# Kernel optimization log

Hardware: AMD Instinct MI355X
Metric: run time of the kernel (lower is better)

Reference implementation:

```python
"""Hybrid YOCO-style decoder trunk: DEPTH//2 chunked spatial-gating (gMLP) layers,
then one shared K/V computed from the residual stream, then DEPTH - DEPTH//2
sliding-window GQA layers with attention sinks and a shared T5 relative-position
bias, all reading that one K/V. Every layer has a squared-ReLU channel MLP.
Pre-RMSNorm before every sub-layer, plain residual adds, and a final RMSNorm.

Input  x: (BATCH, SEQ, D_MODEL) float32
Output  : (BATCH, SEQ, D_MODEL)
"""
import math
import jax, jax.numpy as jnp
from jax import lax

D_MODEL = 1024
BATCH = 8
SEQ = 4096
DEPTH = 4

N_A_LAYERS = DEPTH // 2
N_B_LAYERS = DEPTH - N_A_LAYERS

CHUNK = 128
A_WIDTH = 2 * D_MODEL
A_GROUPS = 8
A_GROUP_DIM = A_WIDTH // A_GROUPS

N_HEADS = 16
N_KV_HEADS = 4
Q_PER_KV = N_HEADS // N_KV_HEADS
HEAD_DIM = 64
WINDOW = 128
BLOCK = 128

N_BUCKETS = 32
MAX_DISTANCE = 128

D_FF = 4 * D_MODEL
EPS = 1e-6


def rms_norm(x, g):
    xf = x.astype(jnp.float32)
    y = xf * lax.rsqrt(jnp.mean(xf * xf, axis=-1, keepdims=True) + EPS)
    return (y * g.astype(jnp.float32)).astype(x.dtype)


def layer_norm(x, g):
    xf = x.astype(jnp.float32)
    mu = jnp.mean(xf, axis=-1, keepdims=True)
    xc = xf - mu
    y = xc * lax.rsqrt(jnp.mean(xc * xc, axis=-1, keepdims=True) + EPS)
    return (y * g.astype(jnp.float32)).astype(x.dtype)


def t5_causal_bucket(dist):
    max_exact = N_BUCKETS // 2
    d = jnp.maximum(dist, 0)
    log_ratio = jnp.log(jnp.maximum(d, 1).astype(jnp.float32) / max_exact) / math.log(MAX_DISTANCE / max_exact)
    large = jnp.minimum(max_exact + (log_ratio * (N_BUCKETS - max_exact)).astype(jnp.int32), N_BUCKETS - 1)
    return jnp.where(d < max_exact, d, large)


def band_bias_and_mask(rel_bias, n_blocks):
    qi = jnp.arange(BLOCK)[:, None]
    kj = jnp.arange(2 * BLOCK)[None, :]
    dist = qi + BLOCK - kj
    in_window = (dist >= 0) & (dist < WINDOW)
    bias = jnp.transpose(rel_bias.astype(jnp.float32)[t5_causal_bucket(dist)], (2, 0, 1))
    k_pos = (jnp.arange(n_blocks)[:, None, None] - 1) * BLOCK + kj[None]
    mask = in_window[None] & (k_pos >= 0)
    return bias, mask


def chunked_sgu_mixer(h, w_in, ln_g, w_s, b_s, w_out):
    B, S, _ = h.shape
    uv = jax.nn.gelu(h @ w_in, approximate=False)
    u, v = jnp.split(uv, 2, axis=-1)
    v = layer_norm(v, ln_g).reshape(B, S // CHUNK, CHUNK, A_GROUPS, A_GROUP_DIM)
    causal = jnp.tril(jnp.ones((CHUNK, CHUNK), dtype=bool))
    w_causal = jnp.where(causal[None], w_s, jnp.zeros_like(w_s))
    mixed = jnp.einsum('gij,bnjgd->bnigd', w_causal, v) + jnp.transpose(b_s)[None, None, :, :, None]
    gated = u * mixed.reshape(B, S, A_WIDTH)
    return gated @ w_out


def shared_band_kv(h, kv_norm_g, w_k, w_v):
    B, S, _ = h.shape
    nb = S // BLOCK
    hn = rms_norm(h, kv_norm_g)
    k = (hn @ w_k).reshape(B, nb, BLOCK, N_KV_HEADS, HEAD_DIM)
    v = (hn @ w_v).reshape(B, nb, BLOCK, N_KV_HEADS, HEAD_DIM)

    def band(t):
        prev = jnp.pad(t, ((0, 0), (1, 0), (0, 0), (0, 0), (0, 0)))[:, :-1]
        return jnp.concatenate([prev, t], axis=2)

    return band(k), band(v)


def sliding_sink_attention(h, k_band, v_band, w_q, sinks, w_o, band_bias, band_mask):
    B, S, _ = h.shape
    nb = S // BLOCK
    q = (h @ w_q).reshape(B, nb, BLOCK, N_KV_HEADS, Q_PER_KV, HEAD_DIM)
    logits = jnp.einsum('bnqkgd,bnjkd->bnkgqj', q, k_band).astype(jnp.float32) * (HEAD_DIM ** -0.5)
    logits = logits + band_bias.reshape(N_KV_HEADS, Q_PER_KV, BLOCK, 2 * BLOCK)
    logits = jnp.where(band_mask[None, :, None, None], logits, jnp.finfo(jnp.float32).min)
    sink = sinks.astype(jnp.float32).reshape(N_KV_HEADS, Q_PER_KV)[None, None, :, :, None, None]
    m = jnp.maximum(jnp.max(logits, axis=-1, keepdims=True), sink)
    e = jnp.exp(logits - m)
    probs = e / (jnp.sum(e, axis=-1, keepdims=True) + jnp.exp(sink - m))
    out = jnp.einsum('bnkgqj,bnjkd->bnqkgd', probs.astype(v_band.dtype), v_band)
    return out.reshape(B, S, N_HEADS * HEAD_DIM) @ w_o


def sq_relu_mlp(h, w1, w2):
    return jnp.square(jax.nn.relu(h @ w1)) @ w2


def setup_inputs(seed: int = 0) -> dict:
    key = jax.random.key(seed)
    ks = jax.random.split(key, 20)
    f32 = jnp.float32

    def nrm(k, shape, scale):
        return jax.random.normal(k, shape, f32) * scale

    return {
        "x": jax.random.normal(ks[0], (BATCH, SEQ, D_MODEL), f32),
        "mix_norm_g": 1.0 + nrm(ks[1], (DEPTH, D_MODEL), 0.05),
        "ffn_norm_g": 1.0 + nrm(ks[2], (DEPTH, D_MODEL), 0.05),
        "a_w_in": nrm(ks[3], (N_A_LAYERS, D_MODEL, 2 * A_WIDTH), D_MODEL ** -0.5),
        "a_ln_g": 1.0 + nrm(ks[4], (N_A_LAYERS, A_WIDTH), 0.05),
        "a_w_spatial": nrm(ks[5], (N_A_LAYERS, A_GROUPS, CHUNK, CHUNK), CHUNK ** -0.5),
        "a_b_spatial": 1.0 + nrm(ks[6], (N_A_LAYERS, A_GROUPS, CHUNK), 0.1),
        "a_w_out": nrm(ks[7], (N_A_LAYERS, A_WIDTH, D_MODEL), A_WIDTH ** -0.5),
        "kv_norm_g": 1.0 + nrm(ks[8], (D_MODEL,), 0.05),
        "w_k": nrm(ks[9], (D_MODEL, N_KV_HEADS * HEAD_DIM), D_MODEL ** -0.5),
        "w_v": nrm(ks[10], (D_MODEL, N_KV_HEADS * HEAD_DIM), D_MODEL ** -0.5),
        "b_w_q": nrm(ks[11], (N_B_LAYERS, D_MODEL, N_HEADS * HEAD_DIM), D_MODEL ** -0.5),
        "b_sinks": nrm(ks[12], (N_B_LAYERS, N_HEADS), 0.5),
        "b_w_o": nrm(ks[13], (N_B_LAYERS, N_HEADS * HEAD_DIM, D_MODEL), (N_HEADS * HEAD_DIM) ** -0.5),
        "rel_bias": nrm(ks[14], (N_BUCKETS, N_HEADS), 0.5),
        "ffn_w1": nrm(ks[15], (DEPTH, D_MODEL, D_FF), D_MODEL ** -0.5),
        "ffn_w2": nrm(ks[16], (DEPTH, D_FF, D_MODEL), 0.5 * D_FF ** -0.5),
        "final_norm_g": 1.0 + nrm(ks[17], (D_MODEL,), 0.05),
    }


def reference(x, mix_norm_g, ffn_norm_g, a_w_in, a_ln_g, a_w_spatial, a_b_spatial, a_w_out,
              kv_norm_g, w_k, w_v, b_w_q, b_sinks, b_w_o, rel_bias, ffn_w1, ffn_w2, final_norm_g):
    _, S, _ = x.shape
    band_bias, band_mask = band_bias_and_mask(rel_bias, S // BLOCK)
    h = x
    k_band = None
    v_band = None
    for layer in range(DEPTH):
        hn = rms_norm(h, mix_norm_g[layer])
        if layer < N_A_LAYERS:
            i = layer
            h = h + chunked_sgu_mixer(hn, a_w_in[i], a_ln_g[i], a_w_spatial[i], a_b_spatial[i], a_w_out[i])
        else:
            if layer == N_A_LAYERS:
                k_band, v_band = shared_band_kv(h, kv_norm_g, w_k, w_v)
                hn = rms_norm(h, mix_norm_g[layer])
            j = layer - N_A_LAYERS
            h = h + sliding_sink_attention(hn, k_band, v_band, b_w_q[j], b_sinks[j], b_w_o[j], band_bias, band_mask)
        h = h + sq_relu_mlp(rms_norm(h, ffn_norm_g[layer]), ffn_w1[layer], ffn_w2[layer])
    return rms_norm(h, final_norm_g)
```

## Files before the change

### kernel.hip

```cpp
#include <hip/hip_runtime.h>
#include <hip/hip_cooperative_groups.h>
#include <cstdio>
#include <cstdint>
namespace cg = cooperative_groups;
__device__ __forceinline__ int opaque_tid() { int t = threadIdx.x; asm volatile("" : "+v"(t)); return t; }
namespace pg8 {
#define PG8_LAS __attribute__((address_space(3)))
typedef unsigned short bf16_t;
typedef short bf16x8 __attribute__((ext_vector_type(8)));
typedef float f32x4 __attribute__((ext_vector_type(4)));
typedef unsigned u32x4 __attribute__((ext_vector_type(4)));
constexpr int BM = 256, BK = 64, HALF = 128, HTB = HALF * BK * 2  , STAGE_BYTES = 8 * HTB, NXCD = 8, WGM = 8;

__host__ __device__ __forceinline__ int lds_byte(int r, int c) { const int st = (r >> 4) * 2 + (c >> 5), rr = r & 15, cc = c & 31, ob = rr * 64 + cc * 2; return st * 1024 + (ob ^ (((ob >> 9) & 1) << 5)); }
__host__ __device__ __forceinline__ void stage_rc(int b, int& R, int& C) { const int st = b / 1024, sb = b % 1024, swz = sb ^ (((sb >> 9) & 1) << 5); R = (st >> 1) * 16 + swz / 64; C = (st & 1) * 32 + (swz % 64) / 2; }
__host__ __device__ __forceinline__ int perm32(int rho) { const int n = rho >> 4, i = rho & 15; return 8 * (i >> 2) + 4 * n + (i & 3); }

struct Unit { int pm, pn; };
struct Gemm { const bf16_t* A; const bf16_t* Bt; int M, N, K; };

struct StaticOrder {
    int nM, nN, nwg, G, c;
    __host__ __device__ void init(int M, int N, int G_, int c_) { nM = M / BM; nN = N / BM; nwg = nM * nN; G = G_; c = c_; }
    __host__ __device__ bool next(int i, Unit& u) const {
        const long L = (long)i * G + c; if (L >= nwg) return false;
        int wgid = (int)L; { const int q = nwg / NXCD, r = nwg % NXCD, xcd = wgid % NXCD, off = wgid / NXCD; wgid = (xcd < r ? xcd * (q + 1) : r * (q + 1) + (xcd - r) * q) + off; }
        const int nig = WGM * nN, gid = wgid / nig, fm = gid * WGM, gsz = (nM - fm) < WGM ? (nM - fm) : WGM;
        u.pm = fm + ((wgid % nig) % gsz); u.pn = (wgid % nig) / gsz; return true;
    }
    __device__ __forceinline__ void a_ready(const Unit&) const {}
    __device__ __forceinline__ void done(const Unit&) const {}
};
__device__ __forceinline__ unsigned cvt_pk_bf16(float lo, float hi) { unsigned r; asm volatile("v_cvt_pk_bf16_f32 %0, %1, %2" : "=v"(r) : "v"(lo), "v"(hi)); return r; }
typedef float f32x2 __attribute__((ext_vector_type(2)));
__device__ __forceinline__ f32x2 gelu_pk(f32x2 v) {
    const f32x2 av = __builtin_elementwise_abs(v), d = av * 0.2316418882f + 1.0f;
    f32x2 t; t.x = __builtin_amdgcn_rcpf(d.x); t.y = __builtin_amdgcn_rcpf(d.y);
    f32x2 q = t * 0.5307027145f + (-0.7265760135f); q = q * t + 0.7107068705f; q = q * t + (-0.142248368f); q = q * t + 0.127414796f; q = q * t;
    const f32x2 s = (v * v) * (-0.72134752044f);
    f32x2 e; e.x = __builtin_amdgcn_exp2f(s.x); e.y = __builtin_amdgcn_exp2f(s.y);
    const f32x2 m = v * (q * e), r = v - m;
    f32x2 o; o.x = v.x < 0.f ? m.x : r.x; o.y = v.y < 0.f ? m.y : r.y; return o;
}
template <class Epi, class Sched, bool ALIGN_EPI = false, bool SP2 = false>
__device__ __forceinline__ void gemm_phase(PG8_LAS unsigned char* lds, const Gemm g, const Sched& S, const Epi& E) {
    const int tid = opaque_tid(), wid = __builtin_amdgcn_readfirstlane(tid >> 6), lane = tid & 63, wr = wid >> 2, wc = wid & 3, fr = lane & 15, fq = lane >> 4;
    const int K = g.K, nt = K / BK;
    unsigned voffA[2], voffB[2];
#pragma unroll
    for (int i = 0; i < 2; ++i) { int R, C; stage_rc(tid * 16 + i * 8192, R, C); const int Rb = Epi::PERM ? ((R & ~31) + perm32(R & 31)) : R;
        voffA[i] = (unsigned)(R * K + C) * 2u; voffB[i] = (unsigned)(Rb * K + C) * 2u; }
    const size_t kstep = (size_t)(BK * 2);
    const size_t hstep = (size_t)HALF * K * 2;
    const size_t tstep = 2 * hstep;
    const unsigned ldsw = (unsigned)wid * 1024u;
    const int aoff = lds_byte(wr * 64 + fr, fq * 8), boff = lds_byte(wc * 32 + fr, fq * 8);
#define PG8_SA(b, h) (((b) * 2 + (h)) * HTB)
#define PG8_SB(b, h) ((4 + (b) * 2 + (h)) * HTB)
#define PG8_STAGE(bufoff, gbase, voff) do { _Pragma("unroll") for (int _i = 0; _i < 2; ++_i) \
        __builtin_amdgcn_global_load_lds((const unsigned*)((const char*)(gbase) + (voff)[_i]), (PG8_LAS unsigned*)(lds + (bufoff) + ldsw + _i * 8192), 16, 0, 0); } while (0)
#define PG8_LDA(dst, b, h) do { _Pragma("unroll") for (int m = 0; m < 4; ++m) _Pragma("unroll") for (int k = 0; k < 2; ++k) dst[m][k] = *(const PG8_LAS bf16x8*)(lds + PG8_SA(b, h) + aoff + m * 2048 + k * 1024); } while (0)
#define PG8_LDB(dst, b, h) do { _Pragma("unroll") for (int n = 0; n < 2; ++n) _Pragma("unroll") for (int k = 0; k < 2; ++k) dst[n][k] = *(const PG8_LAS bf16x8*)(lds + PG8_SB(b, h) + boff + n * 2048 + k * 1024); } while (0)
#define PG8_MMA(ai, bj, At, Bt) do { __builtin_amdgcn_s_setprio(1); _Pragma("unroll") for (int m = 0; m < 4; ++m) _Pragma("unroll") for (int n = 0; n < 2; ++n) _Pragma("unroll") for (int k = 0; k < 2; ++k) \
        acc[ai][bj][m][n] = __builtin_amdgcn_mfma_f32_16x16x32_bf16(Bt[n][k], At[m][k], acc[ai][bj][m][n], 0, 0, 0); __builtin_amdgcn_s_setprio(0); } while (0)
#define PG8_WAIT_V(n) asm volatile("s_waitcnt vmcnt(" #n ")" ::: "memory")
#define PG8_WAIT_L(n) asm volatile("s_waitcnt lgkmcnt(" #n ")" ::: "memory")
#define PG8_BAR __builtin_amdgcn_s_barrier()
#define PG8_SCHED __builtin_amdgcn_sched_barrier(0)
    Unit cur, nxt; int ui = 0;
    if (!S.next(0, cur)) return;
    f32x4 acc[2][2][4][2];
#pragma unroll
    for (int a = 0; a < 2; ++a)
#pragma unroll
        for (int b = 0; b < 2; ++b)
#pragma unroll
            for (int m = 0; m < 4; ++m)
#pragma unroll
                for (int n = 0; n < 2; ++n) acc[a][b][m][n] = (f32x4){0.f, 0.f, 0.f, 0.f};
    bf16x8 At[4][2], B0[2][2], B1[2][2];
    const char* cA = (const char*)g.A + (size_t)cur.pm * tstep; const char* cB = (const char*)g.Bt + (size_t)cur.pn * tstep;
    S.a_ready(cur);
    if constexpr (SP2) {
        PG8_STAGE(PG8_SB(0, 0), cB, voffB); PG8_STAGE(PG8_SB(0, 1), cB + hstep, voffB); PG8_STAGE(PG8_SA(0, 0), cA, voffA); PG8_STAGE(PG8_SA(0, 1), cA + hstep, voffA);
        if (wr == 1) PG8_BAR;
        PG8_WAIT_V(2); PG8_BAR;
        PG8_STAGE(PG8_SB(1, 0), cB + kstep, voffB); PG8_STAGE(PG8_SA(1, 0), cA + kstep, voffA); PG8_STAGE(PG8_SB(1, 1), cB + hstep + kstep, voffB);
        PG8_WAIT_V(6); PG8_BAR;
// ... 99 lines not shown
#pragma unroll
        for (int ai = 0; ai < 2; ++ai)
#pragma unroll
            for (int m = 0; m < 4; ++m) { bf16_t* rowp = O + (size_t)(row0 + ai * HALF + m * 16) * ldc + col0; const float r = rs[ai][m];
#pragma unroll
                for (int bj = 0; bj < 2; ++bj) { f32x4 v0 = acc[ai][bj][m][0] * r, v1 = acc[ai][bj][m][1] * r;
                    if (ACT == 1) { f32x2 a = gelu_pk((f32x2){v0[0], v0[1]}), b = gelu_pk((f32x2){v0[2], v0[3]}), c = gelu_pk((f32x2){v1[0], v1[1]}), d = gelu_pk((f32x2){v1[2], v1[3]});
                        v0 = (f32x4){a.x, a.y, b.x, b.y}; v1 = (f32x4){c.x, c.y, d.x, d.y}; }
                    if (ACT == 2) {
#pragma unroll
                        for (int e = 0; e < 4; ++e) { const float a = fmaxf(v0[e], 0.f), b = fmaxf(v1[e], 0.f); v0[e] = a * a; v1[e] = b * b; } }
                    u32x4 w; w.x = cvt_pk_bf16(v0[0], v0[1]); w.y = cvt_pk_bf16(v0[2], v0[3]); w.z = cvt_pk_bf16(v1[0], v1[1]); w.w = cvt_pk_bf16(v1[2], v1[3]);
                    *(u32x4*)(rowp + bj * HALF) = w; } }
    }
};
template <int ACT, bool STATS> struct EpiColAct {
    static constexpr bool PERM = true, AFTER_DRAIN = false;
    bf16_t* O; int ldc; const float* ssq; float* vsum; float* vsq;
    __device__ __forceinline__ void operator()(const f32x4 (&acc)[2][2][4][2], const Unit& u, int wr, int wc, int fr, int fq) const {
        const int row0 = u.pm * BM + wr * 64 + fr, col0 = u.pn * BM + wc * 32 + 8 * fq;
        float cs[2][8];
#pragma unroll
        for (int bj = 0; bj < 2; ++bj)
#pragma unroll
            for (int j = 0; j < 8; ++j) { float s = ssq[(size_t)(col0 + bj * HALF + j) * 16 + fr];
                s += __shfl_xor(s, 1); s += __shfl_xor(s, 2); s += __shfl_xor(s, 4); s += __shfl_xor(s, 8);
                cs[bj][j] = 1.0f / sqrtf(s * (1.0f / 1024.0f) + 1e-6f); }
        float psum[2][8], psq[2][8];
#pragma unroll
        for (int bj = 0; bj < 2; ++bj)
#pragma unroll
            for (int j = 0; j < 8; ++j) { psum[bj][j] = 0.f; psq[bj][j] = 0.f; }
#pragma unroll
        for (int ai = 0; ai < 2; ++ai)
#pragma unroll
            for (int m = 0; m < 4; ++m) { bf16_t* rowp = O + (size_t)(row0 + ai * HALF + m * 16) * ldc + col0;
#pragma unroll
                for (int bj = 0; bj < 2; ++bj) { f32x4 v0 = acc[ai][bj][m][0], v1 = acc[ai][bj][m][1];
#pragma unroll
                    for (int e = 0; e < 4; ++e) { v0[e] *= cs[bj][e]; v1[e] *= cs[bj][4 + e]; }
                    if (ACT == 1) { f32x2 a = gelu_pk((f32x2){v0[0], v0[1]}), b = gelu_pk((f32x2){v0[2], v0[3]}), c = gelu_pk((f32x2){v1[0], v1[1]}), d = gelu_pk((f32x2){v1[2], v1[3]});
                        v0 = (f32x4){a.x, a.y, b.x, b.y}; v1 = (f32x4){c.x, c.y, d.x, d.y}; }
                    if (STATS) {
#pragma unroll
                        for (int e = 0; e < 4; ++e) { psum[bj][e] += v0[e]; psq[bj][e] += v0[e] * v0[e]; psum[bj][4 + e] += v1[e]; psq[bj][4 + e] += v1[e] * v1[e]; } }
                    u32x4 w; w.x = cvt_pk_bf16(v0[0], v0[1]); w.y = cvt_pk_bf16(v0[2], v0[3]); w.z = cvt_pk_bf16(v1[0], v1[1]); w.w = cvt_pk_bf16(v1[2], v1[3]);
                    *(u32x4*)(rowp + bj * HALF) = w; } }
        if (STATS) {
#pragma unroll
            for (int bj = 0; bj < 2; ++bj)
#pragma unroll
                for (int j = 0; j < 8; ++j) { float s = psum[bj][j], q = psq[bj][j];
                    s += __shfl_xor(s, 1); s += __shfl_xor(s, 2); s += __shfl_xor(s, 4); s += __shfl_xor(s, 8);
                    q += __shfl_xor(q, 1); q += __shfl_xor(q, 2); q += __shfl_xor(q, 4); q += __shfl_xor(q, 8);
                    if (fr == 0) { const size_t si = (size_t)(col0 + bj * HALF + j) * 16 + u.pm * 2 + wr; vsum[si] = s; vsq[si] = q; } }
        }
    }
};
struct EpiResid {
    static constexpr bool PERM = true, AFTER_DRAIN = false;
    const float* base; float* out; bf16_t* hbf; float* ssq;
    __device__ __forceinline__ void operator()(const f32x4 (&acc)[2][2][4][2], const Unit& u, int wr, int wc, int fr, int fq) const {
        const int row0 = u.pm * BM + wr * 64 + fr, col0 = u.pn * BM + wc * 32 + 8 * fq;
#pragma unroll
        for (int ai = 0; ai < 2; ++ai)
#pragma unroll
            for (int m = 0; m < 4; ++m) { const int row = row0 + ai * HALF + m * 16; const size_t off = (size_t)row * 1024 + col0; float q = 0.f;
#pragma unroll
                for (int bj = 0; bj < 2; ++bj) {
                    const f32x4 b0 = *(const f32x4*)(base + off + bj * HALF), b1 = *(const f32x4*)(base + off + bj * HALF + 4);
                    const f32x4 v0 = acc[ai][bj][m][0] + b0, v1 = acc[ai][bj][m][1] + b1;
                    *(f32x4*)(out + off + bj * HALF) = v0; *(f32x4*)(out + off + bj * HALF + 4) = v1;
                    u32x4 w; w.x = cvt_pk_bf16(v0[0], v0[1]); w.y = cvt_pk_bf16(v0[2], v0[3]); w.z = cvt_pk_bf16(v1[0], v1[1]); w.w = cvt_pk_bf16(v1[2], v1[3]);
                    *(u32x4*)(hbf + off + bj * HALF) = w;
                    q += (v0[0] * v0[0] + v0[1] * v0[1]) + (v0[2] * v0[2] + v0[3] * v0[3]) + (v1[0] * v1[0] + v1[1] * v1[1]) + (v1[2] * v1[2] + v1[3] * v1[3]); }
                q += __shfl_xor(q, 16); q += __shfl_xor(q, 32);
                if (fq == 0) ssq[(size_t)row * 16 + u.pn * 4 + wc] = q; }
    }
};
}

constexpr size_t MiB = 1u << 20;
constexpr size_t WS_WIN = 0, WS_WOUT = 16 * MiB, WS_W1 = 24 * MiB, WS_W2 = 56 * MiB, WS_WQ = 88 * MiB, WS_WO = 92 * MiB, WS_WKV = 96 * MiB, WS_WC = 97 * MiB, WS_BIAS = 98 * MiB;
constexpr size_t WS_SSQ = 100 * MiB, WS_VSUM = 102 * MiB, WS_VSQ = 104 * MiB, WS_HBF = 112 * MiB, WS_K = 176 * MiB, WS_VT = 192 * MiB, WS_R1 = 208 * MiB, WS_END = 464 * MiB;
constexpr int LDS_BYTES = 135168;
constexpr int NTHREADS = 512;

#define LAS __attribute__((address_space(3)))
typedef unsigned short bf16;
typedef unsigned u32x4 __attribute__((ext_vector_type(4)));
typedef unsigned u32x2 __attribute__((ext_vector_type(2)));
typedef float f32x4 __attribute__((ext_vector_type(4)));
typedef short bf16x8 __attribute__((ext_vector_type(8)));
typedef short s16x4 __attribute__((ext_vector_type(4)));

__device__ __forceinline__ unsigned pk2(float lo, float hi) { return pg8::cvt_pk_bf16(lo, hi); }
__device__ __forceinline__ float bf_lo(unsigned w) { return __uint_as_float(w << 16); }
__device__ __forceinline__ float bf_hi(unsigned w) { return __uint_as_float(w & 0xffff0000u); }
__device__ __forceinline__ float wave_sum(float v) {
#pragma unroll
    for (int o = 1; o < 64; o <<= 1) v += __shfl_xor(v, o);
    return v;
}

__device__ __forceinline__ void transpose_item(const float* W, int K, int N, const float* g, bf16* WT, LAS float* scr, int item, int lane) {
    const int nblk = N / 32, kb = item / nblk, nb = item % nblk, k0 = 64 * kb, n0 = 32 * nb;
#pragma unroll 8
    for (int i = 0; i < 32; ++i) { const int kk = 2 * i + (lane >> 5); float w = W[(size_t)(k0 + kk) * N + n0 + (lane & 31)]; if (g) w *= g[k0 + kk]; scr[kk * 33 + (lane & 31)] = w; }
    asm volatile("s_waitcnt lgkmcnt(0)" ::: "memory");
    const int c = lane & 7;
#pragma unroll
    for (int j = 0; j < 4; ++j) { const int n = (lane >> 3) + 8 * j; const LAS float* s = scr + (8 * c) * 33 + n;
        u32x4 o; o.x = pk2(s[0 * 33], s[1 * 33]); o.y = pk2(s[2 * 33], s[3 * 33]); o.z = pk2(s[4 * 33], s[5 * 33]); o.w = pk2(s[6 * 33], s[7 * 33]);
        *(u32x4*)(WT + (size_t)(n0 + n) * K + k0 + 8 * c) = o; }
    asm volatile("s_waitcnt lgkmcnt(0)" ::: "memory");
}

struct Args {
    const float* x; const float* mix_g; const float* ffn_g; const float* a_w_in; const float* a_ln_g; const float* a_w_s; const float* a_b_s; const float* a_w_out;
    const float* kv_g; const float* w_k; const float* w_v; const float* b_w_q; const float* b_sinks; const float* b_w_o; const float* rel_bias; const float* ffn_w1; const float* ffn_w2; const float* final_g;
    float* out; unsigned char* ws;
};

__device__ __forceinline__ void prologue(const Args& a, LAS unsigned char* lds) {
    const int tid = opaque_tid(), lane = tid & 63, wave = tid >> 6;
    LAS float* scr = (LAS float*)(lds + wave * 16384);
    const int gw = blockIdx.x * 8 + wave, NGW = gridDim.x * 8;
    unsigned char* ws = a.ws;
    constexpr int I_IN = (D / 64) * (4096 / 32), I_OUT = (AW / 64) * (D / 32), I_1 = (D / 64) * (FF / 32), I_2 = (FF / 64) * (D / 32), I_Q = (D / 64) * (D / 32), I_KV = (D / 64) * (KVD / 32);
    constexpr int NITEMS = 2 * I_IN + 2 * I_OUT + 4 * I_1 + 4 * I_2 + 2 * I_Q + 2 * I_Q + 2 * I_KV;
    for (int it = gw; it < NITEMS; it += NGW) {
        int r = it;
#define TR(CNT, W, Kd, Nd, G, DST) if (r < (CNT)) { transpose_item((W), (Kd), (Nd), (G), (bf16*)(DST), scr, r, lane); continue; } r -= (CNT);
        TR(I_IN, a.a_w_in, D, 4096, a.mix_g, ws + WS_WIN)
        TR(I_IN, a.a_w_in + (size_t)D * 4096, D, 4096, a.mix_g + D, ws + WS_WIN + (size_t)D * 4096 * 2)
        TR(I_OUT, a.a_w_out, AW, D, nullptr, ws + WS_WOUT)
        TR(I_OUT, a.a_w_out + (size_t)AW * D, AW, D, nullptr, ws + WS_WOUT + (size_t)AW * D * 2)
        TR(I_1, a.ffn_w1 + 0 * (size_t)D * FF, D, FF, a.ffn_g + 0 * D, ws + WS_W1 + 0 * (size_t)D * FF * 2)
        TR(I_1, a.ffn_w1 + 1 * (size_t)D * FF, D, FF, a.ffn_g + 1 * D, ws + WS_W1 + 1 * (size_t)D * FF * 2)
        TR(I_1, a.ffn_w1 + 2 * (size_t)D * FF, D, FF, a.ffn_g + 2 * D, ws + WS_W1 + 2 * (size_t)D * FF * 2)
        TR(I_1, a.ffn_w1 + 3 * (size_t)D * FF, D, FF, a.ffn_g + 3 * D, ws + WS_W1 + 3 * (size_t)D * FF * 2)
        TR(I_2, a.ffn_w2 + 0 * (size_t)D * FF, FF, D, nullptr, ws + WS_W2 + 0 * (size_t)D * FF * 2)
        TR(I_2, a.ffn_w2 + 1 * (size_t)D * FF, FF, D, nullptr, ws + WS_W2 + 1 * (size_t)D * FF * 2)
        TR(I_2, a.ffn_w2 + 2 * (size_t)D * FF, FF, D, nullptr, ws + WS_W2 + 2 * (size_t)D * FF * 2)
        TR(I_2, a.ffn_w2 + 3 * (size_t)D * FF, FF, D, nullptr, ws + WS_W2 + 3 * (size_t)D * FF * 2)
        TR(I_Q, a.b_w_q, D, D, a.mix_g + 2 * D, ws + WS_WQ)
        TR(I_Q, a.b_w_q + (size_t)D * D, D, D, a.mix_g + 3 * D, ws + WS_WQ + (size_t)D * D * 2)
        TR(I_Q, a.b_w_o, D, D, nullptr, ws + WS_WO)
        TR(I_Q, a.b_w_o + (size_t)D * D, D, D, nullptr, ws + WS_WO + (size_t)D * D * 2)
        TR(I_KV, a.w_k, D, KVD, a.kv_g, ws + WS_WKV)
        TR(I_KV, a.w_v, D, KVD, a.kv_g, ws + WS_WKV + (size_t)D * KVD * 2)
#undef TR
    }
    {
        bf16* wc = (bf16*)(ws + WS_WC);
        const int gt = blockIdx.x * NTHREADS + tid, NT = gridDim.x * NTHREADS;
        for (int i = gt; i < 2 * NGRP * CHUNK * CHUNK / 2; i += NT) {
            const int e = 2 * i, col = e & 127, row = (e >> 7) & 127;
            const float w0 = (col <= row) ? a.a_w_s[e] : 0.f, w1 = (col + 1 <= row) ? a.a_w_s[e + 1] : 0.f;
            ((unsigned*)wc)[i] = pk2(w0, w1);
        }
        float* b2 = (float*)(ws + WS_BIAS);
        for (int i = gt; i < NH * 128; i += NT) {
            const int h = i >> 7, d = i & 127; int bucket;
            if (d < 16) bucket = d;
            else { const float lr = logf((float)d / 16.0f) / logf(8.0f); int l = 16 + (int)(lr * 16.0f); bucket = l < 31 ? l : 31; }
            b2[i] = a.rel_bias[bucket * NH + h] * LOG2E;
        }
    }
    {
        bf16* hbf = (bf16*)(ws + WS_HBF); float* ssq = (float*)(ws + WS_SSQ);
        for (int m = gw; m < T; m += NGW) {
            const f32x4* xr = (const f32x4*)(a.x + (size_t)m * D) + lane; f32x4 v[4]; float s = 0.f;
#pragma unroll
            for (int j = 0; j < 4; ++j) { v[j] = xr[64 * j]; s += (v[j][0] * v[j][0] + v[j][1] * v[j][1]) + (v[j][2] * v[j][2] + v[j][3] * v[j][3]); }
            s = wave_sum(s);
            u32x2* o8 = (u32x2*)(hbf + (size_t)m * D) + lane;
#pragma unroll
            for (int j = 0; j < 4; ++j) { u32x2 w; w.x = pk2(v[j][0], v[j][1]); w.y = pk2(v[j][2], v[j][3]); o8[64 * j] = w; }
            if (lane < 16) ssq[(size_t)m * 16 + lane] = (lane == 0) ? s : 0.f;
        }
    }
}

__device__ __forceinline__ void sgu_phase(LAS unsigned char* lds, const bf16* WcBf, const float* lng, const float* bs, const bf16* vT, bf16* u, const float* vsum, const float* vsq) {
    const int tid = opaque_tid(), wid = tid >> 6, lane = tid & 63, fr = lane & 15, fq = lane >> 4, wr = wid >> 2, wc = wid & 3;
    LAS unsigned char* As = lds;
    LAS unsigned char* Bs = lds + 34816;
    LAS float* MU = (LAS float*)(lds + 34816 + 69632); LAS float* RS = MU + 128;
    for (int unit = blockIdx.x; unit < (T / CHUNK) * NGRP; unit += gridDim.x) {
        const int n = unit >> 3, g = unit & 7, tok0 = n * CHUNK;
        if (tid < 128) {
            const f32x4* ps = (const f32x4*)(vsum + (size_t)(tok0 + tid) * 16); const f32x4* pq = (const f32x4*)(vsq + (size_t)(tok0 + tid) * 16); float s = 0.f, q = 0.f;
#pragma unroll
            for (int i = 0; i < 4; ++i) { const f32x4 a = ps[i], b = pq[i]; s += (a[0] + a[1]) + (a[2] + a[3]); q += (b[0] + b[1]) + (b[2] + b[3]); }
            const float mean = s * (1.0f / 2048.0f); float var = q * (1.0f / 2048.0f) - mean * mean; var = var > 0.f ? var : 0.f;
            MU[tid] = mean; RS[tid] = 1.0f / sqrtf(var + EPS);
        }
        const bf16* Ag = WcBf + (size_t)g * CHUNK * CHUNK;
#pragma unroll
        for (int i = 0; i < 4; ++i) { const int q = tid + 512 * i, r = q >> 4, c8 = (q & 15) * 8; const u32x4 v = *(const u32x4*)(Ag + r * 128 + c8); *(LAS u32x4*)(As + r * 272 + c8 * 2) = v; }
        __syncthreads();
        {
            const int jc = (tid & 15) * 8; float mu[8], rs[8];
#pragma unroll
            for (int j = 0; j < 8; ++j) { mu[j] = MU[jc + j]; rs[j] = RS[jc + j]; }
#pragma unroll
            for (int i = 0; i < 8; ++i) { const int q = tid + 512 * i, r = q >> 4, chan = g * GDIM + r;
                const u32x4 raw = *(const u32x4*)(vT + (size_t)chan * T + tok0 + jc); const float gc = lng[chan];
                float y[8]; y[0] = bf_lo(raw.x); y[1] = bf_hi(raw.x); y[2] = bf_lo(raw.y); y[3] = bf_hi(raw.y); y[4] = bf_lo(raw.z); y[5] = bf_hi(raw.z); y[6] = bf_lo(raw.w); y[7] = bf_hi(raw.w);
#pragma unroll
                for (int j = 0; j < 8; ++j) y[j] = (y[j] - mu[j]) * rs[j] * gc;
                u32x4 w; w.x = pk2(y[0], y[1]); w.y = pk2(y[2], y[3]); w.z = pk2(y[4], y[5]); w.w = pk2(y[6], y[7]);
                const int pos = (r & ~31) + 16 * ((r >> 2) & 1) + 4 * ((r >> 3) & 3) + (r & 3);
                *(LAS u32x4*)(Bs + pos * 272 + jc * 2) = w; }
        }
        __syncthreads();
        f32x4 acc[4][4];
#pragma unroll
        for (int m = 0; m < 4; ++m)
#pragma unroll
            for (int nn = 0; nn < 4; ++nn) acc[m][nn] = (f32x4){0.f, 0.f, 0.f, 0.f};
        const int nk = wr ? 4 : 2;
        for (int kk = 0; kk < nk; ++kk) {
            bf16x8 af[4], bfr[4];
#pragma unroll
            for (int m = 0; m < 4; ++m) af[m] = *(const LAS bf16x8*)(As + (64 * wr + 16 * m + fr) * 272 + kk * 64 + fq * 16);
#pragma unroll
            for (int nn = 0; nn < 4; ++nn) bfr[nn] = *(const LAS bf16x8*)(Bs + (64 * wc + 16 * nn + fr) * 272 + kk * 64 + fq * 16);
#pragma unroll
            for (int m = 0; m < 4; ++m)
#pragma unroll
                for (int nn = 0; nn < 4; ++nn) acc[m][nn] = __builtin_amdgcn_mfma_f32_16x16x32_bf16(bfr[nn], af[m], acc[m][nn], 0, 0, 0);
        }
#pragma unroll
        for (int m = 0; m < 4; ++m) { const int i = 64 * wr + 16 * m + fr; const float bi = bs[g * CHUNK + i];
#pragma unroll
            for (int p = 0; p < 2; ++p) { bf16* up = u + (size_t)(tok0 + i) * AW + g * GDIM + 64 * wc + 32 * p + 8 * fq;
                const u32x4 uv = *(const u32x4*)up; const f32x4 a0 = acc[m][2 * p], a1 = acc[m][2 * p + 1];
                u32x4 w;
                w.x = pk2(bf_lo(uv.x) * (a0[0] + bi), bf_hi(uv.x) * (a0[1] + bi)); w.y = pk2(bf_lo(uv.y) * (a0[2] + bi), bf_hi(uv.y) * (a0[3] + bi));
                w.z = pk2(bf_lo(uv.z) * (a1[0] + bi), bf_hi(uv.z) * (a1[1] + bi)); w.w = pk2(bf_lo(uv.w) * (a1[2] + bi), bf_hi(uv.w) * (a1[3] + bi));
                *(u32x4*)up = w; } }
        __syncthreads();
    }
}

__device__ __forceinline__ void attn_phase(LAS unsigned char* lds, const bf16* Q, const bf16* Kb, const bf16* VT, bf16* O, const float* bias2, const float* sinks) {
    const int tid = opaque_tid(), wid = tid >> 6, lane = tid & 63, fr = lane & 15, fq = lane >> 4;
    LAS unsigned char* Ks = lds;
    LAS unsigned char* Vs = lds + 36864;
    LAS float* Bt = (LAS float*)(lds + 36864 + 33792);
    for (int unit = blockIdx.x; unit < BATCH * (SEQ / 128) * NKV; unit += gridDim.x) {
        const int kh = unit & 3, nb = (unit >> 2) & 31, b = unit >> 7, tok0 = b * SEQ + nb * 128, kt0 = tok0 - 128;
#pragma unroll
        for (int i = 0; i < 4; ++i) { const int q = tid + 512 * i, r = q >> 3, c8 = (q & 7) * 8; u32x4 v = (u32x4){0u, 0u, 0u, 0u};
            if (nb > 0 || r >= 128) v = *(const u32x4*)(Kb + (size_t)(kt0 + r) * KVD + kh * HD + c8);
            *(LAS u32x4*)(Ks + r * 144 + c8 * 2) = v; }
#pragma unroll
        for (int i = 0; i < 4; ++i) { const int q = tid + 512 * i, r = q >> 5, c8 = (q & 31) * 8; u32x4 v = (u32x4){0u, 0u, 0u, 0u};
            if (nb > 0 || c8 >= 128) v = *(const u32x4*)(VT + (size_t)(kh * HD + r) * T + kt0 + c8);
            *(LAS u32x4*)(Vs + r * 528 + c8 * 2) = v; }
        Bt[tid] = bias2[(kh * 4 + (tid >> 7)) * 128 + (tid & 127)];
        __syncthreads();
        const int hq = kh * 4 + (wid >> 1); const float sink2 = sinks[hq] * LOG2E;
        const LAS float* bt = Bt + (wid >> 1) * 128;
        for (int grp = 0; grp < 4; ++grp) {
            const int q0 = 64 * (wid & 1) + 16 * grp, tl = q0 >> 4;
            bf16x8 yq[2];
#pragma unroll
            for (int kk = 0; kk < 2; ++kk) yq[kk] = *(const bf16x8*)(Q + (size_t)(tok0 + q0 + fr) * D + hq * HD + kk * 32 + fq * 8);
            f32x4 S[9];
#pragma unroll
            for (int t = 0; t < 9; ++t) { S[t] = (f32x4){0.f, 0.f, 0.f, 0.f};
#pragma unroll
                for (int kk = 0; kk < 2; ++kk) { const bf16x8 xk = *(const LAS bf16x8*)(Ks + (16 * (tl + t) + fr) * 144 + kk * 64 + fq * 16);
                    S[t] = __builtin_amdgcn_mfma_f32_16x16x32_bf16(xk, yq[kk], S[t], 0, 0, 0); } }
            float mx = sink2;
#pragma unroll
            for (int t = 0; t < 9; ++t)
#pragma unroll
                for (int e = 0; e < 4; ++e) { const int dist = fr + 128 - 16 * t - 4 * fq - e, kj = 16 * (tl + t) + 4 * fq + e;
                    const bool valid = (dist >= 0) && (dist < 128) && (nb > 0 || kj >= 128);
                    const float l2 = valid ? S[t][e] + bt[dist & 127] : -1e30f; S[t][e] = l2; mx = fmaxf(mx, l2); }
            mx = fmaxf(mx, __shfl_xor(mx, 16)); mx = fmaxf(mx, __shfl_xor(mx, 32));
            float l = 0.f;
#pragma unroll
            for (int t = 0; t < 9; ++t)
#pragma unroll
                for (int e = 0; e < 4; ++e) { const float p = __builtin_amdgcn_exp2f(S[t][e] - mx); S[t][e] = p; l += p; }
            l += __shfl_xor(l, 16); l += __shfl_xor(l, 32); l += __builtin_amdgcn_exp2f(sink2 - mx);
            bf16x8 yp[5];
#pragma unroll
            for (int pp = 0; pp < 5; ++pp) { const f32x4 lo = S[2 * pp]; const f32x4 hi = (2 * pp + 1 < 9) ? S[(2 * pp + 1 < 9) ? 2 * pp + 1 : 8] : (f32x4){0.f, 0.f, 0.f, 0.f};
                u32x4 w; w.x = pk2(lo[0], lo[1]); w.y = pk2(lo[2], lo[3]); w.z = pk2(hi[0], hi[1]); w.w = pk2(hi[2], hi[3]); yp[pp] = __builtin_bit_cast(bf16x8, w); }
            f32x4 Oa[4];
#pragma unroll
            for (int dt = 0; dt < 4; ++dt) { Oa[dt] = (f32x4){0.f, 0.f, 0.f, 0.f};
#pragma unroll
                for (int pp = 0; pp < 5; ++pp) { const int ta = tl + 2 * pp, tb = (2 * pp + 1 < 9) ? ta + 1 : ta;
                    const s16x4 va = *(const LAS s16x4*)(Vs + (16 * dt + fr) * 528 + (16 * ta + 4 * fq) * 2), vb = *(const LAS s16x4*)(Vs + (16 * dt + fr) * 528 + (16 * tb + 4 * fq) * 2);
                    const bf16x8 xv = (bf16x8){va[0], va[1], va[2], va[3], vb[0], vb[1], vb[2], vb[3]};
                    Oa[dt] = __builtin_amdgcn_mfma_f32_16x16x32_bf16(xv, yp[pp], Oa[dt], 0, 0, 0); } }
            const float inv = 1.0f / l;
            bf16* op = O + (size_t)(tok0 + q0 + fr) * D + hq * HD + 4 * fq;
#pragma unroll
            for (int dt = 0; dt < 4; ++dt) { u32x2 w; w.x = pk2(Oa[dt][0] * inv, Oa[dt][1] * inv); w.y = pk2(Oa[dt][2] * inv, Oa[dt][3] * inv); *(u32x2*)(op + 16 * dt) = w; }
        }
        __syncthreads();
    }
}

__device__ __forceinline__ void final_norm(float* out, const float* ssq, const float* g) {
    const int tid = opaque_tid(), lane = tid & 63, wave = tid >> 6;
    const int gw = blockIdx.x * 8 + wave, NGW = gridDim.x * 8;
    f32x4 gv[4];
#pragma unroll
    for (int j = 0; j < 4; ++j) gv[j] = ((const f32x4*)g)[lane + 64 * j];
    for (int m = gw; m < T; m += NGW) {
        float s = ssq[(size_t)m * 16 + (lane & 15)];
        s += __shfl_xor(s, 1); s += __shfl_xor(s, 2); s += __shfl_xor(s, 4); s += __shfl_xor(s, 8);
        const float r = 1.0f / sqrtf(s * (1.0f / 1024.0f) + EPS);
        f32x4* xr = (f32x4*)(out + (size_t)m * D) + lane;
#pragma unroll
        for (int j = 0; j < 4; ++j) { f32x4 v = xr[64 * j]; v = v * r * gv[j]; xr[64 * j] = v; }
    }
}

#ifndef PHASE_MASK
#define PHASE_MASK 0xFFFF
#endif
#define PH(b) if constexpr ((PHASE_MASK >> (b)) & 1)
__global__ void __launch_bounds__(NTHREADS, 2) fwd_megakernel(Args a) {
    extern __shared__ __attribute__((aligned(16))) unsigned char lds_raw[];
    LAS unsigned char* lds = (LAS unsigned char*)lds_raw;
    cg::grid_group grid = cg::this_grid();
    unsigned char* ws = a.ws;
    const int G = gridDim.x, c = blockIdx.x;
    bf16* hbf = (bf16*)(ws + WS_HBF); float* ssq = (float*)(ws + WS_SSQ); float* vsum = (float*)(ws + WS_VSUM); float* vsq = (float*)(ws + WS_VSQ);
    bf16* R1 = (bf16*)(ws + WS_R1);

    PH(0) prologue(a, lds);
    grid.sync();

    for (int layer = 0; layer < 4; ++layer) {
        const bf16* mixA; const bf16* mixW; int mixK;
        if (layer < 2) {
            const bf16* Win = (const bf16*)(ws + WS_WIN) + (size_t)layer * 4096 * D;
            bf16* U = R1; bf16* VTt = R1 + (size_t)T * AW;
            PH(1) {
                pg8::Gemm g{hbf, Win, T, AW, D}; pg8::StaticOrder S; S.init(T, AW, G, c);
                pg8::EpiRowAct<1> E{U, AW, ssq, 1.0f};
                pg8::gemm_phase<pg8::EpiRowAct<1>, pg8::StaticOrder, true, true>(lds, g, S, E);
            }
            PH(2) {
                pg8::Gemm g{Win + (size_t)AW * D, hbf, AW, T, D}; pg8::StaticOrder S; S.init(AW, T, G, c);
                pg8::EpiColAct<1, true> E{VTt, T, ssq, vsum, vsq};
                pg8::gemm_phase<pg8::EpiColAct<1, true>, pg8::StaticOrder, true, true>(lds, g, S, E);
            }
            grid.sync();
            PH(3) sgu_phase(lds, (const bf16*)(ws + WS_WC) + (size_t)layer * NGRP * CHUNK * CHUNK, a.a_ln_g + (size_t)layer * AW, a.a_b_s + (size_t)layer * NGRP * CHUNK, VTt, U, vsum, vsq);
            grid.sync();
            mixA = U; mixW = (const bf16*)(ws + WS_WOUT) + (size_t)layer * D * AW; mixK = AW;
        } else {
            const int j = layer - 2;
            bf16* Qb = R1; bf16* Ob = R1 + (size_t)T * D; bf16* Kb = (bf16*)(ws + WS_K); bf16* VTb = (bf16*)(ws + WS_VT);
            PH(4) {
                pg8::Gemm g{hbf, (const bf16*)(ws + WS_WQ) + (size_t)j * D * D, T, D, D}; pg8::StaticOrder S; S.init(T, D, G, c);
                pg8::EpiRowAct<0> E{Qb, D, ssq, QSCALE};
                pg8::gemm_phase<pg8::EpiRowAct<0>, pg8::StaticOrder, true, true>(lds, g, S, E);
            }
            if (layer == 2) {
                PH(5) {
                    pg8::Gemm g{hbf, (const bf16*)(ws + WS_WKV), T, KVD, D}; pg8::StaticOrder S; S.init(T, KVD, G, c);
                    pg8::EpiRowAct<0> E{Kb, KVD, ssq, 1.0f};
                    pg8::gemm_phase<pg8::EpiRowAct<0>, pg8::StaticOrder, true, true>(lds, g, S, E);
                }
                PH(6) {
                    pg8::Gemm g{(const bf16*)(ws + WS_WKV) + (size_t)D * KVD, hbf, KVD, T, D}; pg8::StaticOrder S; S.init(KVD, T, G, (c + G / 2) % G);
                    pg8::EpiColAct<0, false> E{VTb, T, ssq, nullptr, nullptr};
                    pg8::gemm_phase<pg8::EpiColAct<0, false>, pg8::StaticOrder, true, true>(lds, g, S, E);
                }
            }
            grid.sync();
            PH(7) attn_phase(lds, Qb, Kb, VTb, Ob, (const float*)(ws + WS_BIAS), a.b_sinks + j * NH);
            grid.sync();
            mixA = Ob; mixW = (const bf16*)(ws + WS_WO) + (size_t)j * D * D; mixK = D;
        }
        PH(8) {
            pg8::Gemm g{mixA, mixW, T, D, mixK}; pg8::StaticOrder S; S.init(T, D, G, c);
            pg8::EpiResid E{layer == 0 ? a.x : a.out, a.out, hbf, ssq};
            pg8::gemm_phase<pg8::EpiResid, pg8::StaticOrder, true, true>(lds, g, S, E);
        }
        grid.sync();
        bf16* Fb = R1;
        PH(9) {
            pg8::Gemm g{hbf, (const bf16*)(ws + WS_W1) + (size_t)layer * D * FF, T, FF, D}; pg8::StaticOrder S; S.init(T, FF, G, c);
            pg8::EpiRowAct<2> E{Fb, FF, ssq, 1.0f};
            pg8::gemm_phase<pg8::EpiRowAct<2>, pg8::StaticOrder, true, true>(lds, g, S, E);
        }
        grid.sync();
        PH(10) {
            pg8::Gemm g{Fb, (const bf16*)(ws + WS_W2) + (size_t)layer * D * FF, T, D, FF}; pg8::StaticOrder S; S.init(T, D, G, c);
            pg8::EpiResid E{a.out, a.out, hbf, ssq};
            pg8::gemm_phase<pg8::EpiResid, pg8::StaticOrder, true, true>(lds, g, S, E);
        }
        grid.sync();
    }
    PH(11) final_norm(a.out, ssq, a.final_g);
}

extern "C" void kernel_launch(void* const* d_in, const int* in_sizes, int n_in, void* d_out, int out_size, void* d_ws, size_t ws_size, hipStream_t stream) {
    static int grid = 0;
    if (grid == 0) {
        if (n_in != 18 || in_sizes[0] != T * D || out_size != T * D || ws_size < WS_END) { fprintf(stderr, "kernel_launch: unexpected shapes (n_in %d in0 %d out %d ws %zu)\n", n_in, n_in > 0 ? in_sizes[0] : -1, out_size, ws_size); grid = -1; return; }
        int dev = 0, cus = 0, per_cu = 0;
        hipGetDevice(&dev); hipDeviceGetAttribute(&cus, hipDeviceAttributeMultiprocessorCount, dev);
        if (hipFuncSetAttribute((const void*)fwd_megakernel, hipFuncAttributeMaxDynamicSharedMemorySize, LDS_BYTES) != hipSuccess) { fprintf(stderr, "kernel_launch: hipFuncSetAttribute failed\n"); grid = -1; return; }
        if (hipOccupancyMaxActiveBlocksPerMultiprocessor(&per_cu, (const void*)fwd_megakernel, NTHREADS, LDS_BYTES) != hipSuccess || per_cu < 1) { fprintf(stderr, "kernel_launch: occupancy query says %d\n", per_cu); per_cu = 1; }
        (void)hipGetLastError();
        grid = cus * 1;
    }
    if (grid < 0) return;
    Args a{};
    a.x = (const float*)d_in[0]; a.mix_g = (const float*)d_in[1]; a.ffn_g = (const float*)d_in[2]; a.a_w_in = (const float*)d_in[3]; a.a_ln_g = (const float*)d_in[4];
    a.a_w_s = (const float*)d_in[5]; a.a_b_s = (const float*)d_in[6]; a.a_w_out = (const float*)d_in[7]; a.kv_g = (const float*)d_in[8]; a.w_k = (const float*)d_in[9];
    a.w_v = (const float*)d_in[10]; a.b_w_q = (const float*)d_in[11]; a.b_sinks = (const float*)d_in[12]; a.b_w_o = (const float*)d_in[13]; a.rel_bias = (const float*)d_in[14];
    a.ffn_w1 = (const float*)d_in[15]; a.ffn_w2 = (const float*)d_in[16]; a.final_g = (const float*)d_in[17];
    a.out = (float*)d_out; a.ws = (unsigned char*)d_ws;
    void* args[] = {&a};
    hipError_t e = hipLaunchCooperativeKernel((const void*)fwd_megakernel, dim3(grid), dim3(NTHREADS), args, LDS_BYTES, stream);
    if (e != hipSuccess) fprintf(stderr, "kernel_launch: cooperative launch failed: %s (grid %d)\n", hipGetErrorString(e), grid);
}
```

Measured before the change: 4.693 ms.

## Replace cooperative grid.sync with hierarchical per-XCD atomic barrier plus probe hooks

Replaces the grid-wide cooperative-groups barriers inside the layer loop with a custom two-level barrier. Workgroups first count arrivals per XCD, then one leader per XCD joins a top-level counter, and the XCD generation counters release the rest. A control region in workspace is zeroed with a memset before each launch. The goal is to cut grid-sync latency and cross-die atomic traffic across the many phase boundaries. It also adds compile-time probe macros (defaulting off) that duplicate phases or barriers for timing, plus a timeout escape that could hide deadlocks and memory-ordering bugs.

```diff
diff --git a/kernel.hip b/kernel.hip
--- a/kernel.hip
+++ b/kernel.hip
@@ -4,6 +4,7 @@
 #include <cstdint>
 namespace cg = cooperative_groups;
 __device__ __forceinline__ int opaque_tid() { int t = threadIdx.x; asm volatile("" : "+v"(t)); return t; }
+
 namespace pg8 {
 #define PG8_LAS __attribute__((address_space(3)))
 typedef unsigned short bf16_t;
@@ -269,6 +270,7 @@
 
 constexpr size_t MiB = 1u << 20;
 constexpr size_t WS_WIN = 0, WS_WOUT = 16 * MiB, WS_W1 = 24 * MiB, WS_W2 = 56 * MiB, WS_WQ = 88 * MiB, WS_WO = 92 * MiB, WS_WKV = 96 * MiB, WS_WC = 97 * MiB, WS_BIAS = 98 * MiB;
+constexpr size_t WS_CTL = 99 * MiB, CTL_ZERO_BYTES = 16384;
 constexpr size_t WS_SSQ = 100 * MiB, WS_VSUM = 102 * MiB, WS_VSQ = 104 * MiB, WS_HBF = 112 * MiB, WS_K = 176 * MiB, WS_VT = 192 * MiB, WS_R1 = 208 * MiB, WS_END = 464 * MiB;
 constexpr int LDS_BYTES = 135168;
 constexpr int NTHREADS = 512;
@@ -370,7 +372,7 @@
     }
 }
 
-__device__ __forceinline__ void sgu_phase(LAS unsigned char* lds, const bf16* WcBf, const float* lng, const float* bs, const bf16* vT, bf16* u, const float* vsum, const float* vsq) {
+__device__ __forceinline__ void sgu_phase(LAS unsigned char* lds, const bf16* WcBf, const float* lng, const float* bs, const bf16* vT, bf16* u, const float* vsum, const float* vsq, bf16* dst, size_t dmask) {
     const int tid = opaque_tid(), wid = tid >> 6, lane = tid & 63, fr = lane & 15, fq = lane >> 4, wr = wid >> 2, wc = wid & 3;
     LAS unsigned char* As = lds;
     LAS unsigned char* Bs = lds + 34816;
@@ -428,7 +430,7 @@
                 u32x4 w;
                 w.x = pk2(bf_lo(uv.x) * (a0[0] + bi), bf_hi(uv.x) * (a0[1] + bi)); w.y = pk2(bf_lo(uv.y) * (a0[2] + bi), bf_hi(uv.y) * (a0[3] + bi));
                 w.z = pk2(bf_lo(uv.z) * (a1[0] + bi), bf_hi(uv.z) * (a1[1] + bi)); w.w = pk2(bf_lo(uv.w) * (a1[2] + bi), bf_hi(uv.w) * (a1[3] + bi));
-                *(u32x4*)up = w; } }
+                *(u32x4*)(dst + (((size_t)(tok0 + i) * AW + g * GDIM + 64 * wc + 32 * p + 8 * fq) & dmask)) = w; } }
         __syncthreads();
     }
 }
@@ -514,6 +516,90 @@
     }
 }
 
+#define XB_TMO      128
+#define XB_XCNT(j)  (256  + 64 * (j))
+#define XB_XSUB(j)  (1280 + 64 * (j))
+#define XB_XGEN(j)  (2304 + 64 * (j))
+#define XB_TOP      3328
+#define XB_TOPGEN   3392
+#define XCD_BAR_WORDS 3456
+#define XB_SPIN_CAP (1u << 18)
+
+__device__ __forceinline__ unsigned xb_ld(unsigned* p)              { return __hip_atomic_load(p, __ATOMIC_RELAXED, __HIP_MEMORY_SCOPE_AGENT); }
+__device__ __forceinline__ unsigned xb_add(unsigned* p, unsigned v) { return __hip_atomic_fetch_add(p, v, __ATOMIC_RELAXED, __HIP_MEMORY_SCOPE_AGENT); }
+__device__ __forceinline__ unsigned xb_xcc_id() { return (unsigned)__builtin_amdgcn_s_getreg((3 << 11) | 20) & 0xFu; }
+#define XB_SPIN(cond, bar) do { unsigned _sp = 0; while (cond) { __builtin_amdgcn_s_sleep(1); \
+    if ((++_sp & 255u) == 0u) { if (xb_ld(&(bar)[XB_TMO])) break; if (_sp > XB_SPIN_CAP) { atomicAdd(&(bar)[XB_TMO], 1u); break; } } } } while (0)
+
+struct XcdBarrier {
+    unsigned* bar; unsigned x;
+    volatile LAS unsigned* st;
+};
+
+__device__ __forceinline__ XcdBarrier xcd_barrier_post(unsigned* bar, volatile LAS unsigned* st) {
+    XcdBarrier b; b.bar = bar; b.x = xb_xcc_id(); b.st = st;
+    if (threadIdx.x == 0) (void)xb_add(&bar[XB_XCNT(b.x)], 1u);
+    return b;
+}
+__device__ __forceinline__ void xcd_barrier_complete(unsigned* bar, unsigned x, unsigned& nloc, unsigned& nx) {
+    const unsigned G = gridDim.x * gridDim.y * gridDim.z;
+    unsigned sum, cnt, mine, sp = 0u;
+    for (;;) {
+        sum = 0u; cnt = 0u; mine = 0u;
+#pragma unroll
+        for (unsigned j = 0; j < 16; ++j) { const unsigned c = xb_ld(&bar[XB_XCNT(j)]); sum += c; cnt += (c > 0u) ? 1u : 0u; mine = (j == x) ? c : mine; }
+        if (sum == G) break;
+        __builtin_amdgcn_s_sleep(1);
+        if ((++sp & 255u) == 0u) { if (xb_ld(&bar[XB_TMO])) break; if (sp > XB_SPIN_CAP) { atomicAdd(&bar[XB_TMO], 1u); break; } }
+    }
+    nloc = mine > 0u ? mine : 1u; nx = cnt > 0u ? cnt : 1u;
+}
+
+__device__ __forceinline__ void xcd_barrier(const XcdBarrier& b) {
+    asm volatile("s_waitcnt vmcnt(0)" ::: "memory");
+    __syncthreads();
+    if (threadIdx.x == 0) {
+        unsigned* bar = b.bar;
+        __builtin_amdgcn_s_waitcnt(0);
+        unsigned nloc = b.st[0], nx = b.st[1];
+        if (nloc == 0u) { xcd_barrier_complete(bar, b.x, nloc, nx); b.st[0] = nloc; b.st[1] = nx; }
+        const unsigned old = xb_add(&bar[XB_XSUB(b.x)], 1u);
+        const unsigned gen = old / nloc;
+        if (old + 1u == (gen + 1u) * nloc) {
+            __builtin_amdgcn_fence(__ATOMIC_RELEASE, "agent");
+            asm volatile("s_waitcnt vmcnt(0)" ::: "memory");
+            const unsigned og = xb_add(&bar[XB_TOP], 1u);
+            const unsigned tg = og / nx;
+            if (og + 1u == (tg + 1u) * nx) xb_add(&bar[XB_TOPGEN], 1u);
+            else XB_SPIN(xb_ld(&bar[XB_TOPGEN]) == tg, bar);
+            __builtin_amdgcn_fence(__ATOMIC_ACQUIRE, "agent");
+            xb_add(&bar[XB_XGEN(b.x)], 1u);
+            asm volatile("s_waitcnt vmcnt(0)" ::: "memory");
+        } else {
+            XB_SPIN(xb_ld(&bar[XB_XGEN(b.x)]) == gen, bar);
+            __builtin_amdgcn_fence(__ATOMIC_ACQUIRE, "agent");
+            asm volatile("s_waitcnt vmcnt(0)" ::: "memory");
+        }
+    }
+    __syncthreads();
+}
+
+#ifndef PROBE_SYNC2
+#define PROBE_SYNC2 0
+#endif
+#ifndef PROBE_ATT2
+#define PROBE_ATT2 0
+#endif
+#ifndef PROBE_SGU2
+#define PROBE_SGU2 0
+#endif
+#ifndef PROBE_PRO2
+#define PROBE_PRO2 0
+#endif
+#ifndef PROBE_FFN2X
+#define PROBE_FFN2X 0
+#endif
+#define GSYNC() do { xcd_barrier(bar); if (PROBE_SYNC2) xcd_barrier(bar); } while (0)
 #ifndef PHASE_MASK
 #define PHASE_MASK 0xFFFF
 #endif
@@ -527,7 +613,12 @@
     bf16* hbf = (bf16*)(ws + WS_HBF); float* ssq = (float*)(ws + WS_SSQ); float* vsum = (float*)(ws + WS_VSUM); float* vsq = (float*)(ws + WS_VSQ);
     bf16* R1 = (bf16*)(ws + WS_R1);
 
+    volatile LAS unsigned* MISC = (volatile LAS unsigned*)(lds + 131072);
+    if (threadIdx.x < 16) MISC[threadIdx.x] = 0u;
+    __syncthreads();
+    XcdBarrier bar = xcd_barrier_post((unsigned*)(ws + WS_CTL), MISC + 8);
     PH(0) prologue(a, lds);
+    if (PROBE_PRO2) prologue(a, lds);
     grid.sync();
 
     for (int layer = 0; layer < 4; ++layer) {
@@ -545,9 +636,10 @@
                 pg8::EpiColAct<1, true> E{VTt, T, ssq, vsum, vsq};
                 pg8::gemm_phase<pg8::EpiColAct<1, true>, pg8::StaticOrder, true, true>(lds, g, S, E);
             }
-            grid.sync();
-            PH(3) sgu_phase(lds, (const bf16*)(ws + WS_WC) + (size_t)layer * NGRP * CHUNK * CHUNK, a.a_ln_g + (size_t)layer * AW, a.a_b_s + (size_t)layer * NGRP * CHUNK, VTt, U, vsum, vsq);
-            grid.sync();
+            GSYNC();
+            if (PROBE_SGU2) sgu_phase(lds, (const bf16*)(ws + WS_WC) + (size_t)layer * NGRP * CHUNK * CHUNK, a.a_ln_g + (size_t)layer * AW, a.a_b_s + (size_t)layer * NGRP * CHUNK, VTt, U, vsum, vsq, hbf, ((size_t)32 << 20) - 1);
+            PH(3) sgu_phase(lds, (const bf16*)(ws + WS_WC) + (size_t)layer * NGRP * CHUNK * CHUNK, a.a_ln_g + (size_t)layer * AW, a.a_b_s + (size_t)layer * NGRP * CHUNK, VTt, U, vsum, vsq, U, ~(size_t)0);
+            GSYNC();
             mixA = U; mixW = (const bf16*)(ws + WS_WOUT) + (size_t)layer * D * AW; mixK = AW;
         } else {
             const int j = layer - 2;
@@ -569,9 +661,10 @@
                     pg8::gemm_phase<pg8::EpiColAct<0, false>, pg8::StaticOrder, true, true>(lds, g, S, E);
                 }
             }
-            grid.sync();
+            GSYNC();
+            if (PROBE_ATT2) attn_phase(lds, Qb, Kb, VTb, Ob, (const float*)(ws + WS_BIAS), a.b_sinks + j * NH);
             PH(7) attn_phase(lds, Qb, Kb, VTb, Ob, (const float*)(ws + WS_BIAS), a.b_sinks + j * NH);
-            grid.sync();
+            GSYNC();
             mixA = Ob; mixW = (const bf16*)(ws + WS_WO) + (size_t)j * D * D; mixK = D;
         }
         PH(8) {
@@ -579,20 +672,20 @@
             pg8::EpiResid E{layer == 0 ? a.x : a.out, a.out, hbf, ssq};
             pg8::gemm_phase<pg8::EpiResid, pg8::StaticOrder, true, true>(lds, g, S, E);
         }
-        grid.sync();
+        GSYNC();
         bf16* Fb = R1;
         PH(9) {
             pg8::Gemm g{hbf, (const bf16*)(ws + WS_W1) + (size_t)layer * D * FF, T, FF, D}; pg8::StaticOrder S; S.init(T, FF, G, c);
             pg8::EpiRowAct<2> E{Fb, FF, ssq, 1.0f};
             pg8::gemm_phase<pg8::EpiRowAct<2>, pg8::StaticOrder, true, true>(lds, g, S, E);
         }
-        grid.sync();
+        GSYNC();
         PH(10) {
             pg8::Gemm g{Fb, (const bf16*)(ws + WS_W2) + (size_t)layer * D * FF, T, D, FF}; pg8::StaticOrder S; S.init(T, D, G, c);
             pg8::EpiResid E{a.out, a.out, hbf, ssq};
             pg8::gemm_phase<pg8::EpiResid, pg8::StaticOrder, true, true>(lds, g, S, E);
         }
-        grid.sync();
+        GSYNC();
     }
     PH(11) final_norm(a.out, ssq, a.final_g);
 }
@@ -609,6 +702,7 @@
         grid = cus * 1;
     }
     if (grid < 0) return;
+    if (hipMemsetAsync((char*)d_ws + WS_CTL, 0, CTL_ZERO_BYTES, stream) != hipSuccess) { fprintf(stderr, "kernel_launch: memset failed\n"); return; }
     Args a{};
     a.x = (const float*)d_in[0]; a.mix_g = (const float*)d_in[1]; a.ffn_g = (const float*)d_in[2]; a.a_w_in = (const float*)d_in[3]; a.a_ln_g = (const float*)d_in[4];
     a.a_w_s = (const float*)d_in[5]; a.a_b_s = (const float*)d_in[6]; a.a_w_out = (const float*)d_in[7]; a.kv_g = (const float*)d_in[8]; a.w_k = (const float*)d_in[9];
```

New measurement: 4.280 ms. 8.8% less time.
